# Performance work log

Measured on AMD Instinct MI355X. Metric: run time of the kernel, lower is better.

Reference implementation:

```python
"""One layer of a bidirectional hybrid encoder trunk (Hymba-style parallel head groups).

Layer (pre-RMSNorm everywhere, shared residual stream):
  x = x + 1/2 * SwiGLU_1(RMSNorm(x))                      # macaron first half-step FFN
  h = RMSNorm(x); P = h @ W_in                            # ONE combined projection
  P -> [A: q,k,v for 8 dilated-attention heads | B: q,k,v for 8 differential heads]
  A: QK-norm + partial rotary, LongNet mixture of dilated sliding windows
     (128,1),(512,4),(2048,16), centred, keys gathered by stride,
     per-pattern outputs combined by their softmax denominators
  B: QK-norm + partial rotary, differential attention softmax(Q1K1) - lam*softmax(Q2K2)
  per-head output RMS norms, concat over head groups, ONE output projection W_out
  x = x + mix
  x = x + 1/2 * SwiGLU_2(RMSNorm(x))                      # macaron second half-step FFN

Input x: (BATCH, SEQ, D_MODEL) float32. Output: (BATCH, SEQ, D_MODEL).
"""
import jax, jax.numpy as jnp
from jax import lax
import numpy as np

D_MODEL = 2048
BATCH = 2
SEQ = 4096
DEPTH = 1

HEAD_DIM = 128
MIX_WIDTH = D_MODEL
A_WIDTH = MIX_WIDTH // 2
B_WIDTH = MIX_WIDTH - A_WIDTH
A_HEADS = A_WIDTH // HEAD_DIM
B_SUB_DIM = HEAD_DIM // 2
B_HEADS = B_WIDTH // (2 * B_SUB_DIM)
B_VDIM = 2 * B_SUB_DIM
IN_WIDTH = 3 * A_WIDTH + 3 * B_WIDTH
D_FF = 5632
ROPE_THETA = 500000.0
ROPE_FRACTION = 4
DILATED_PATTERNS = ((128, 1), (512, 4), (2048, 16))
Q_BLOCK = 128
EPS = 1e-6


def rms_norm(x, g):
    x32 = x.astype(jnp.float32)
    y = x32 * lax.rsqrt(jnp.mean(x32 * x32, axis=-1, keepdims=True) + EPS)
    return (y * g.astype(jnp.float32)).astype(x.dtype)


def swiglu_ffn(x, g, w_in, w_out):
    h = rms_norm(x, g)
    gate, up = jnp.split(h @ w_in, 2, axis=-1)
    return (jax.nn.silu(gate) * up) @ w_out


def partial_rope(x):
    S, hd = x.shape[1], x.shape[-1]
    rd = hd // ROPE_FRACTION
    half = rd // 2
    inv = ROPE_THETA ** (-jnp.arange(0, rd, 2, dtype=jnp.float32) / rd)
    ang = jnp.arange(S, dtype=jnp.float32)[:, None] * inv[None, :]
    bshape = (S,) + (1,) * (x.ndim - 3) + (half,)
    cos = jnp.cos(ang).reshape(bshape).astype(x.dtype)
    sin = jnp.sin(ang).reshape(bshape).astype(x.dtype)
    x1, x2, xp = x[..., :half], x[..., half:rd], x[..., rd:]
    return jnp.concatenate([x1 * cos - x2 * sin, x2 * cos + x1 * sin, xp], axis=-1)


def dilated_offsets():
    offs = []
    for window, dil in DILATED_PATTERNS:
        half = window // (2 * dil)
        offs.append(dil * jnp.arange(-half, half + 1, dtype=jnp.int32))
    return offs


def dilated_mixture_attention(q, k, v):
    B, H, S, hd = q.shape
    scale = hd ** -0.5
    offsets = dilated_offsets()

    def block(i):
        start = i * Q_BLOCK
        qb = lax.dynamic_slice_in_dim(q, start, Q_BLOCK, axis=2)
        pos = start + jnp.arange(Q_BLOCK, dtype=jnp.int32)
        outs, lses = [], []
        for offs in offsets:
            kpos = pos[:, None] + offs[None, :]
            valid = (kpos >= 0) & (kpos < S)
            idx = jnp.clip(kpos, 0, S - 1)
            kg = k[:, :, idx]
            vg = v[:, :, idx]
            s = jnp.einsum('bhqd,bhqkd->bhqk', qb, kg).astype(jnp.float32) * scale
            s = jnp.where(valid[None, None], s, -jnp.inf)
            lse = jax.nn.logsumexp(s, axis=-1)
            p = jnp.exp(s - lse[..., None])
            outs.append(jnp.einsum('bhqk,bhqkd->bhqd', p.astype(v.dtype), vg))
            lses.append(lse)
        o = jnp.stack(outs, axis=3)
        w = jax.nn.softmax(jnp.stack(lses, axis=-1), axis=-1)
        return jnp.einsum('bhqg,bhqgd->bhqd', w.astype(v.dtype), o)

    out = lax.map(block, jnp.arange(S // Q_BLOCK))
    return out.transpose(1, 2, 0, 3, 4).reshape(B, H, S, hd)


def differential_attention(q, k, v, lam):
    B, H, S = q.shape[:3]
    scale = q.shape[-1] ** -0.5

    def block(i):
        qb = lax.dynamic_slice_in_dim(q, i * Q_BLOCK, Q_BLOCK, axis=2)
        s = jnp.einsum('bhqcd,bhkcd->bhcqk', qb, k).astype(jnp.float32) * scale
        p = jax.nn.softmax(s, axis=-1)
        a = p[:, :, 0] - lam * p[:, :, 1]
        return jnp.einsum('bhqk,bhkd->bhqd', a.astype(v.dtype), v)

    out = lax.map(block, jnp.arange(S // Q_BLOCK))
    return out.transpose(1, 2, 0, 3, 4).reshape(B, H, S, v.shape[-1])


def hybrid_layer(x, layer_idx, ffn1_norm, ffn1_w_in, ffn1_w_out, mix_norm, w_in,
                 a_q_norm, a_k_norm, b_q_norm, b_k_norm,
                 lambda_q1, lambda_k1, lambda_q2, lambda_k2,
                 a_out_norm, b_out_norm, w_out, ffn2_norm, ffn2_w_in, ffn2_w_out):
    B, S, _ = x.shape
    x = x + 0.5 * swiglu_ffn(x, ffn1_norm, ffn1_w_in, ffn1_w_out)

    h = rms_norm(x, mix_norm)
    proj = h @ w_in
    a_q, a_k, a_v, b_q, b_k, b_v = jnp.split(
        proj, np.cumsum([A_WIDTH] * 3 + [B_WIDTH] * 2).tolist(), axis=-1)

    a_q = partial_rope(rms_norm(a_q.reshape(B, S, A_HEADS, HEAD_DIM), a_q_norm))
    a_k = partial_rope(rms_norm(a_k.reshape(B, S, A_HEADS, HEAD_DIM), a_k_norm))
    a_v = a_v.reshape(B, S, A_HEADS, HEAD_DIM)
    a_o = dilated_mixture_attention(a_q.transpose(0, 2, 1, 3), a_k.transpose(0, 2, 1, 3),
                                    a_v.transpose(0, 2, 1, 3))
    a_o = rms_norm(a_o, a_out_norm)

    b_q = partial_rope(rms_norm(b_q.reshape(B, S, B_HEADS, 2, B_SUB_DIM), b_q_norm))
    b_k = partial_rope(rms_norm(b_k.reshape(B, S, B_HEADS, 2, B_SUB_DIM), b_k_norm))
    b_v = b_v.reshape(B, S, B_HEADS, B_VDIM)
    lambda_init = 0.8 - 0.6 * float(np.exp(-0.3 * layer_idx))
    lam = (jnp.exp(jnp.sum(lambda_q1.astype(jnp.float32) * lambda_k1.astype(jnp.float32)))
           - jnp.exp(jnp.sum(lambda_q2.astype(jnp.float32) * lambda_k2.astype(jnp.float32)))
           + lambda_init)
    b_o = differential_attention(b_q.transpose(0, 2, 1, 3, 4), b_k.transpose(0, 2, 1, 3, 4),
                                 b_v.transpose(0, 2, 1, 3), lam)
    b_o = rms_norm(b_o, b_out_norm) * (1.0 - lambda_init)

    mixed = jnp.concatenate([a_o.transpose(0, 2, 1, 3).reshape(B, S, A_WIDTH),
                             b_o.transpose(0, 2, 1, 3).reshape(B, S, B_WIDTH)], axis=-1)
    x = x + mixed @ w_out

    x = x + 0.5 * swiglu_ffn(x, ffn2_norm, ffn2_w_in, ffn2_w_out)
    return x


def setup_inputs(seed: int = 0) -> dict:
    key = jax.random.key(seed)
    ks = jax.random.split(key, 20)
    f32 = jnp.float32

    def nrm(k, shape, scale):
        return jax.random.normal(k, shape, f32) * scale

    def gain(k, shape):
        return 1.0 + 0.02 * jax.random.normal(k, shape, f32)

    return {
        "x": jax.random.normal(ks[0], (BATCH, SEQ, D_MODEL), f32),
        "ffn1_norm": gain(ks[1], (DEPTH, D_MODEL)),
        "ffn1_w_in": nrm(ks[2], (DEPTH, D_MODEL, 2 * D_FF), D_MODEL ** -0.5),
        "ffn1_w_out": nrm(ks[3], (DEPTH, D_FF, D_MODEL), D_FF ** -0.5),
        "mix_norm": gain(ks[4], (DEPTH, D_MODEL)),
        "w_in": nrm(ks[5], (DEPTH, D_MODEL, IN_WIDTH), D_MODEL ** -0.5),
        "a_q_norm": gain(ks[6], (DEPTH, HEAD_DIM)),
        "a_k_norm": gain(ks[7], (DEPTH, HEAD_DIM)),
        "b_q_norm": gain(ks[8], (DEPTH, B_SUB_DIM)),
        "b_k_norm": gain(ks[9], (DEPTH, B_SUB_DIM)),
        "lambda_q1": nrm(ks[10], (DEPTH, B_SUB_DIM), 0.1),
        "lambda_k1": nrm(ks[11], (DEPTH, B_SUB_DIM), 0.1),
        "lambda_q2": nrm(ks[12], (DEPTH, B_SUB_DIM), 0.1),
        "lambda_k2": nrm(ks[13], (DEPTH, B_SUB_DIM), 0.1),
        "a_out_norm": gain(ks[14], (DEPTH, HEAD_DIM)),
        "b_out_norm": gain(ks[15], (DEPTH, B_VDIM)),
        "w_out": nrm(ks[16], (DEPTH, MIX_WIDTH, D_MODEL), MIX_WIDTH ** -0.5),
        "ffn2_norm": gain(ks[17], (DEPTH, D_MODEL)),
        "ffn2_w_in": nrm(ks[18], (DEPTH, D_MODEL, 2 * D_FF), D_MODEL ** -0.5),
        "ffn2_w_out": nrm(ks[19], (DEPTH, D_FF, D_MODEL), D_FF ** -0.5),
    }


def reference(x, ffn1_norm, ffn1_w_in, ffn1_w_out, mix_norm, w_in,
              a_q_norm, a_k_norm, b_q_norm, b_k_norm,
              lambda_q1, lambda_k1, lambda_q2, lambda_k2,
              a_out_norm, b_out_norm, w_out, ffn2_norm, ffn2_w_in, ffn2_w_out):
    for l in range(DEPTH):
        x = hybrid_layer(x, l, ffn1_norm[l], ffn1_w_in[l], ffn1_w_out[l], mix_norm[l], w_in[l],
                         a_q_norm[l], a_k_norm[l], b_q_norm[l], b_k_norm[l],
                         lambda_q1[l], lambda_k1[l], lambda_q2[l], lambda_k2[l],
                         a_out_norm[l], b_out_norm[l], w_out[l],
                         ffn2_norm[l], ffn2_w_in[l], ffn2_w_out[l])
    return x
```

## Files before the change

kernel.hip:

```cpp
#include <hip/hip_runtime.h>
#include <hip/hip_cooperative_groups.h>
#include <cstdio>
#include <cstdint>
#include <cmath>
namespace cg = cooperative_groups;
__device__ __forceinline__ int lane_opaque() { unsigned z = 0u; asm volatile("" : "+v"(z)); return (int)__builtin_amdgcn_mbcnt_hi(~0u, __builtin_amdgcn_mbcnt_lo(~0u, z)); }
__device__ __forceinline__ float shflx(float v, int mask, int lane) { return __builtin_bit_cast(float, __builtin_amdgcn_ds_bpermute((lane ^ mask) << 2, __builtin_bit_cast(int, v))); }
namespace pg8 {
#define PG8_LAS __attribute__((address_space(3)))
typedef unsigned short bf16_t;
typedef short bf16x8 __attribute__((ext_vector_type(8)));
typedef float f32x4 __attribute__((ext_vector_type(4)));
typedef unsigned u32x4 __attribute__((ext_vector_type(4)));
constexpr int BM = 256, BK = 64, HALF = 128, HTB = HALF * BK * 2  , STAGE_BYTES = 8 * HTB, NXCD = 8, WGM = 8;

__host__ __device__ __forceinline__ int lds_byte(int r, int c) { const int st = (r >> 4) * 2 + (c >> 5), rr = r & 15, cc = c & 31, ob = rr * 64 + cc * 2; return st * 1024 + (ob ^ (((ob >> 9) & 1) << 5)); }
__host__ __device__ __forceinline__ void stage_rc(int b, int& R, int& C) { const int st = b / 1024, sb = b % 1024, swz = sb ^ (((sb >> 9) & 1) << 5); R = (st >> 1) * 16 + swz / 64; C = (st & 1) * 32 + (swz % 64) / 2; }
__host__ __device__ __forceinline__ int perm32(int rho) { const int n = rho >> 4, i = rho & 15; return 8 * (i >> 2) + 4 * n + (i & 3); }

struct Unit { int pm, pn; };
struct Gemm { const bf16_t* A; const bf16_t* Bt; int M, N, K, ld; };

struct StaticOrder {
    int nM, nN, nwg, G, c;
    __host__ __device__ void init(int M, int N, int G_, int c_) { nM = M / BM; nN = N / BM; nwg = nM * nN; G = G_; c = c_; }
    __host__ __device__ bool next(int i, Unit& u) const {
        const long L = (long)i * G + c; if (L >= nwg) return false;
        int wgid = (int)L; { const int q = nwg / NXCD, r = nwg % NXCD, xcd = wgid % NXCD, off = wgid / NXCD; wgid = (xcd < r ? xcd * (q + 1) : r * (q + 1) + (xcd - r) * q) + off; }
        const int nig = WGM * nN, gid = wgid / nig, fm = gid * WGM, gsz = (nM - fm) < WGM ? (nM - fm) : WGM;
        u.pm = fm + ((wgid % nig) % gsz); u.pn = (wgid % nig) / gsz; return true;
    }
    __device__ __forceinline__ void a_ready(const Unit&) const {}
    __device__ __forceinline__ void done(const Unit&) const {}
};

__device__ __forceinline__ unsigned cvt_pk_bf16(float lo, float hi) { unsigned r; asm volatile("v_cvt_pk_bf16_f32 %0, %1, %2" : "=v"(r) : "v"(lo), "v"(hi)); return r; }
typedef float f32x2 __attribute__((ext_vector_type(2)));

typedef unsigned u32x2 __attribute__((ext_vector_type(2)));
constexpr int LDK = 2176, LDQ = 6272;
__device__ __forceinline__ float fast_silu(float g) { return g * __builtin_amdgcn_rcpf(1.0f + __expf(-g)); }

struct EpiSwiGLU {
    static constexpr bool PERM = true, AFTER_DRAIN = false;
    bf16_t* O; int ldc; const float* rowss;
    __device__ __forceinline__ void operator()(f32x4 (&acc)[2][2][4][2], const Unit& u, int wr, int wc, int fr, int fq) const {
        const int row0 = u.pm * BM + wr * 64 + fr; const int col0 = u.pn * HALF + wc * 32 + 8 * fq;
        float rsv[2][4];
#pragma unroll
        for (int ai = 0; ai < 2; ++ai)
#pragma unroll
            for (int m = 0; m < 4; ++m) rsv[ai][m] = rowss ? rowss[row0 + ai * HALF + m * 16] : 0.f;
#pragma unroll
        for (int ai = 0; ai < 2; ++ai)
#pragma unroll
            for (int m = 0; m < 4; ++m) rsv[ai][m] = rowss ? __builtin_amdgcn_rsqf(rsv[ai][m] * (1.0f / 2048.0f) + 1e-6f) : 1.0f;
        asm volatile("" : "+v"(rsv[0][0]), "+v"(rsv[0][1]), "+v"(rsv[0][2]), "+v"(rsv[0][3]), "+v"(rsv[1][0]), "+v"(rsv[1][1]), "+v"(rsv[1][2]), "+v"(rsv[1][3]));
#pragma unroll
        for (int ai = 0; ai < 2; ++ai)
#pragma unroll
            for (int m = 0; m < 4; ++m) {
                const int row = row0 + ai * HALF + m * 16;
                const float rs = rsv[ai][m];
                f32x4 g0 = acc[ai][0][m][0] * rs, g1 = acc[ai][0][m][1] * rs, u0 = acc[ai][1][m][0] * rs, u1 = acc[ai][1][m][1] * rs;
                u32x4 w;
                w.x = cvt_pk_bf16(fast_silu(g0[0]) * u0[0], fast_silu(g0[1]) * u0[1]); w.y = cvt_pk_bf16(fast_silu(g0[2]) * u0[2], fast_silu(g0[3]) * u0[3]);
                w.z = cvt_pk_bf16(fast_silu(g1[0]) * u1[0], fast_silu(g1[1]) * u1[1]); w.w = cvt_pk_bf16(fast_silu(g1[2]) * u1[2], fast_silu(g1[3]) * u1[3]);
                *(u32x4*)(O + (size_t)row * ldc + col0) = w;
            }
    }
};

template <bool BASE_F32, bool WRITE_XN, bool WRITE_OUT> struct EpiResid {
    static constexpr bool PERM = false, AFTER_DRAIN = false;
    const float* base; float* out; bf16_t* xn; float* rowss; float alpha;
    __device__ __forceinline__ void operator()(f32x4 (&acc)[2][2][4][2], const Unit& u, int wr, int wc, int fr, int fq) const {
        const int row0 = u.pm * BM + wr * 64 + fr; const int col0 = u.pn * BM + wc * 32 + 4 * fq;
#pragma unroll
        for (int ai = 0; ai < 2; ++ai) {
            f32x4 bpre[4][2][2];
#pragma unroll
            for (int m = 0; m < 4; ++m) { const int row = row0 + ai * HALF + m * 16;
#pragma unroll
                for (int bj = 0; bj < 2; ++bj)
#pragma unroll
                    for (int n = 0; n < 2; ++n) {
                        if (BASE_F32) bpre[m][bj][n] = *(const f32x4*)(base + (size_t)row * 2048 + col0 + bj * HALF + n * 16);
                        else { const u32x2 w = *(const u32x2*)(xn + (size_t)row * LDK + col0 + bj * HALF + n * 16);
                               bpre[m][bj][n] = (f32x4){__builtin_bit_cast(float, w.x << 16), __builtin_bit_cast(float, w.x & 0xffff0000u), __builtin_bit_cast(float, w.y << 16), __builtin_bit_cast(float, w.y & 0xffff0000u)}; }
                    } }
#pragma unroll
            for (int m = 0; m < 4; ++m) {
                const int row = row0 + ai * HALF + m * 16; float ss = 0.f;
#pragma unroll
                for (int bj = 0; bj < 2; ++bj)
#pragma unroll
                    for (int n = 0; n < 2; ++n) {
                        const f32x4 o = bpre[m][bj][n] + acc[ai][bj][m][n] * alpha;
                        if (WRITE_OUT) *(f32x4*)(out + (size_t)row * 2048 + col0 + bj * HALF + n * 16) = o;
                        if (WRITE_XN) {
                            ss += (o[0] * o[0] + o[1] * o[1]) + (o[2] * o[2] + o[3] * o[3]);
                            u32x2 w; w.x = cvt_pk_bf16(o[0], o[1]); w.y = cvt_pk_bf16(o[2], o[3]);
                            *(u32x2*)(xn + (size_t)row * LDK + col0 + bj * HALF + n * 16) = w;
                        }
                    }
                if (WRITE_XN) { ss += shflx(ss, 16, fq * 16 + fr); ss += shflx(ss, 32, fq * 16 + fr); if (fq == 0) atomicAdd(rowss + row, ss); }
            }
            asm volatile("" ::: "memory");
        }
    }
};

struct EpiQKV {
    static constexpr bool PERM = false, AFTER_DRAIN = false;
    bf16_t* O; const float* rowss; const float* gtab;
    const float* ropeA; const float* ropeB;
    PG8_LAS float* xch;
    __device__ __forceinline__ void operator()(f32x4 (&acc)[2][2][4][2], const Unit& u, int wr, int wc, int fr, int fq) const {
        asm volatile("" : "+v"(fr), "+v"(fq));
        const int region = u.pn >> 2;
        const int row0 = u.pm * BM + wr * 64 + fr;
#pragma unroll
        for (int ai = 0; ai < 2; ++ai)
#pragma unroll
            for (int m = 0; m < 4; ++m) {
                const float rs = __builtin_amdgcn_rsqf(rowss[row0 + ai * HALF + m * 16] * (1.0f / 2048.0f) + 1e-6f);
#pragma unroll
                for (int bj = 0; bj < 2; ++bj)
#pragma unroll
                    for (int n = 0; n < 2; ++n) acc[ai][bj][m][n] = acc[ai][bj][m][n] * rs;
            }
        const bool isv = (region == 2) || (region == 5);
        if (!isv) {
            const bool isA = region < 2;
#pragma unroll
            for (int ai = 0; ai < 2; ++ai)
#pragma unroll
                for (int m = 0; m < 4; ++m)
#pragma unroll
                    for (int bj = 0; bj < 2; ++bj) {
                        const f32x4 a = acc[ai][bj][m][0], b = acc[ai][bj][m][1];
                        float s = ((a[0] * a[0] + a[1] * a[1]) + (a[2] * a[2] + a[3] * a[3])) + ((b[0] * b[0] + b[1] * b[1]) + (b[2] * b[2] + b[3] * b[3]));
                        s += shflx(s, 16, fq * 16 + fr); s += shflx(s, 32, fq * 16 + fr);
                        if (fq == 0) xch[((ai * HALF + wr * 64 + m * 16 + fr) * 2 + bj) * 4 + wc] = s;
                    }
            asm volatile("s_waitcnt lgkmcnt(0)" ::: "memory"); __builtin_amdgcn_s_barrier(); asm volatile("" ::: "memory");
            const float* gptr = gtab + (region < 2 ? region : region - 1) * 128;
            const int dbase = isA ? wc * 32 : (wc & 1) * 32;
            f32x4 gv[2]; gv[0] = *(const f32x4*)(gptr + dbase + 4 * fq); gv[1] = *(const f32x4*)(gptr + dbase + 16 + 4 * fq);
            const float qs = region == 0 ? (0.08838834764831845f * 1.4426950408889634f) : (region == 3 ? (0.125f * 1.4426950408889634f) : 1.0f);
#pragma unroll
            for (int ai = 0; ai < 2; ++ai)
#pragma unroll
                for (int m = 0; m < 4; ++m) {
                    const int rl = ai * HALF + wr * 64 + m * 16 + fr; const int spos = (u.pm * BM + rl) & 4095;
#pragma unroll
                    for (int bj = 0; bj < 2; ++bj) {
                        const f32x4 p = *(const PG8_LAS f32x4*)(xch + (rl * 2 + bj) * 4);
                        float rn;
                        if (isA) rn = __builtin_amdgcn_rsqf(((p[0] + p[1]) + (p[2] + p[3])) * (1.0f / 128.0f) + 1e-6f);
                        else rn = __builtin_amdgcn_rsqf(((wc < 2) ? (p[0] + p[1]) : (p[2] + p[3])) * (1.0f / 64.0f) + 1e-6f);
                        f32x4 v0 = acc[ai][bj][m][0] * rn * gv[0], v1 = acc[ai][bj][m][1] * rn * gv[1];
                        if (isA) {
                            if (wc == 0) {
                                const f32x4 cs = *(const f32x4*)(ropeA + spos * 16 + 4 * fq), sn = *(const f32x4*)(ropeA + 4096 * 16 + spos * 16 + 4 * fq);
                                const f32x4 x1 = v0, x2 = v1; v0 = x1 * cs - x2 * sn; v1 = x2 * cs + x1 * sn;
                            }
                        } else {
                            if ((wc & 1) == 0) {
                                const f32x4 cs = *(const f32x4*)(ropeB + spos * 8 + 4 * (fq & 1)), sn = *(const f32x4*)(ropeB + 4096 * 8 + spos * 8 + 4 * (fq & 1));
                                f32x4 pt; pt[0] = shflx(v0[0], 32, fq * 16 + fr); pt[1] = shflx(v0[1], 32, fq * 16 + fr); pt[2] = shflx(v0[2], 32, fq * 16 + fr); pt[3] = shflx(v0[3], 32, fq * 16 + fr);
                                v0 = (fq < 2) ? (v0 * cs - pt * sn) : (v0 * cs + pt * sn);
                            }
                        }
                        acc[ai][bj][m][0] = v0 * qs; acc[ai][bj][m][1] = v1 * qs;
                    }
                }
        }
        const int col0 = u.pn * BM + wc * 32 + 4 * fq;
#pragma unroll
        for (int ai = 0; ai < 2; ++ai)
#pragma unroll
            for (int m = 0; m < 4; ++m) { bf16_t* rowp = O + (size_t)(row0 + ai * HALF + m * 16) * LDQ + col0;
#pragma unroll
                for (int bj = 0; bj < 2; ++bj)
#pragma unroll
                    for (int n = 0; n < 2; ++n) { const f32x4 v = acc[ai][bj][m][n]; u32x2 w; w.x = cvt_pk_bf16(v[0], v[1]); w.y = cvt_pk_bf16(v[2], v[3]); *(u32x2*)(rowp + bj * HALF + n * 16) = w; } }
    }
};
template <class Epi, class Sched, bool ALIGN_EPI = false, bool SP2 = false>
__device__ __forceinline__ void gemm_phase(PG8_LAS unsigned char* lds, const Gemm g, const Sched& S, const Epi& E, const int wid_s) {
    const int lane_ = lane_opaque();
    const int tid = wid_s * 64 + lane_, wid = wid_s, lane = tid & 63, wr = wid >> 2, wc = wid & 3, fr = lane & 15, fq = lane >> 4;
    const int K = g.ld, nt = g.K / BK;
    unsigned voffA[2], voffB[2];
#pragma unroll
    for (int i = 0; i < 2; ++i) { int R, C; stage_rc(tid * 16 + i * 8192, R, C); const int Rb = Epi::PERM ? ((R & ~31) + perm32(R & 31)) : R;
        voffA[i] = (unsigned)(R * K + C) * 2u; voffB[i] = (unsigned)(Rb * K + C) * 2u; }
    const size_t kstep = (size_t)(BK * 2);
    const size_t hstep = (size_t)HALF * K * 2;
    const size_t tstep = 2 * hstep;
    const unsigned ldsw = (unsigned)wid * 1024u;
    const int aoff = lds_byte(wr * 64 + fr, fq * 8), boff = lds_byte(wc * 32 + fr, fq * 8);
#define PG8_SA(b, h) (((b) * 2 + (h)) * HTB)
#define PG8_SB(b, h) ((4 + (b) * 2 + (h)) * HTB)
#define PG8_STAGE(bufoff, gbase, voff) do { _Pragma("unroll") for (int _i = 0; _i < 2; ++_i) \
        __builtin_amdgcn_global_load_lds((const unsigned*)((const char*)(gbase) + (voff)[_i]), (PG8_LAS unsigned*)(lds + (bufoff) + ldsw + _i * 8192), 16, 0, 0); } while (0)
#define PG8_LDA(dst, b, h) do { _Pragma("unroll") for (int m = 0; m < 4; ++m) _Pragma("unroll") for (int k = 0; k < 2; ++k) dst[m][k] = *(const PG8_LAS bf16x8*)(lds + PG8_SA(b, h) + aoff + m * 2048 + k * 1024); } while (0)
#define PG8_LDB(dst, b, h) do { _Pragma("unroll") for (int n = 0; n < 2; ++n) _Pragma("unroll") for (int k = 0; k < 2; ++k) dst[n][k] = *(const PG8_LAS bf16x8*)(lds + PG8_SB(b, h) + boff + n * 2048 + k * 1024); } while (0)
#define PG8_MMA(ai, bj, At, Bt) do { __builtin_amdgcn_s_setprio(1); _Pragma("unroll") for (int m = 0; m < 4; ++m) _Pragma("unroll") for (int n = 0; n < 2; ++n) _Pragma("unroll") for (int k = 0; k < 2; ++k) \
        acc[ai][bj][m][n] = __builtin_amdgcn_mfma_f32_16x16x32_bf16(Bt[n][k], At[m][k], acc[ai][bj][m][n], 0, 0, 0); __builtin_amdgcn_s_setprio(0); } while (0)
#define PG8_WAIT_V(n) asm volatile("s_waitcnt vmcnt(" #n ")" ::: "memory")
#define PG8_WAIT_L(n) asm volatile("s_waitcnt lgkmcnt(" #n ")" ::: "memory")
#define PG8_BAR __builtin_amdgcn_s_barrier()
#define PG8_SCHED __builtin_amdgcn_sched_barrier(0)
    Unit cur, nxt; int ui = 0;
    if (!S.next(0, cur)) return;
    f32x4 acc[2][2][4][2];
#pragma unroll
    for (int a = 0; a < 2; ++a)
#pragma unroll
        for (int b = 0; b < 2; ++b)
#pragma unroll
            for (int m = 0; m < 4; ++m)
#pragma unroll
                for (int n = 0; n < 2; ++n) acc[a][b][m][n] = (f32x4){0.f, 0.f, 0.f, 0.f};
    bf16x8 At[4][2], B0[2][2], B1[2][2];
    const char* cA = (const char*)g.A + (size_t)cur.pm * tstep; const char* cB = (const char*)g.Bt + (size_t)cur.pn * tstep;
    S.a_ready(cur);
    if constexpr (SP2) {
        PG8_STAGE(PG8_SB(0, 0), cB, voffB); PG8_STAGE(PG8_SB(0, 1), cB + hstep, voffB); PG8_STAGE(PG8_SA(0, 0), cA, voffA); PG8_STAGE(PG8_SA(0, 1), cA + hstep, voffA);
        if (wr == 1) PG8_BAR;
        PG8_WAIT_V(2); PG8_BAR;
        PG8_STAGE(PG8_SB(1, 0), cB + kstep, voffB); PG8_STAGE(PG8_SA(1, 0), cA + kstep, voffA); PG8_STAGE(PG8_SB(1, 1), cB + hstep + kstep, voffB);
        PG8_WAIT_V(6); PG8_BAR;
    } else {
        PG8_STAGE(PG8_SB(0, 0), cB, voffB); PG8_STAGE(PG8_SA(0, 0), cA, voffA); PG8_STAGE(PG8_SB(0, 1), cB + hstep, voffB); PG8_STAGE(PG8_SA(0, 1), cA + hstep, voffA);
        if (wr == 1) PG8_BAR;
        PG8_WAIT_V(4); PG8_BAR;
        PG8_STAGE(PG8_SB(1, 0), cB + kstep, voffB); PG8_STAGE(PG8_SA(1, 0), cA + kstep, voffA); PG8_STAGE(PG8_SB(1, 1), cB + hstep + kstep, voffB);
        PG8_WAIT_V(6); PG8_BAR;
    }
    for (;;) {
        const bool has_next = S.next(ui + 1, nxt);
        const char* nA = has_next ? (const char*)g.A + (size_t)nxt.pm * tstep : cA; const char* nB = has_next ? (const char*)g.Bt + (size_t)nxt.pn * tstep : cB;
        for (int t = 0; t < nt; t += 2) {
            const bool last = (t == nt - 2);
            const char* a1 = cA + (size_t)(t + 1) * kstep;
            const char* a2 = last ? nA : cA + (size_t)(t + 2) * kstep; const char* b2 = last ? nB : cB + (size_t)(t + 2) * kstep;
            const char* a3 = a2 + kstep; const char* b3 = b2 + kstep;
            if (last && has_next) S.a_ready(nxt);
            if constexpr (SP2) {
            PG8_LDB(B0, 0, 0); PG8_LDB(B1, 0, 1); PG8_SCHED; PG8_LDA(At, 0, 0); PG8_STAGE(PG8_SA(1, 1), a1 + hstep, voffA);
            PG8_WAIT_V(8); PG8_WAIT_L(0); PG8_BAR; PG8_MMA(0, 0, At, B0); PG8_MMA(0, 1, At, B1); PG8_BAR; PG8_SCHED;
            PG8_LDA(At, 0, 1); PG8_STAGE(PG8_SB(0, 0), b2, voffB); PG8_STAGE(PG8_SB(0, 1), b2 + hstep, voffB); PG8_STAGE(PG8_SA(0, 0), a2, voffA);
            PG8_WAIT_V(8); PG8_WAIT_L(0); PG8_BAR; PG8_MMA(1, 0, At, B0); PG8_MMA(1, 1, At, B1); PG8_BAR; PG8_SCHED;
            PG8_LDB(B0, 1, 0); PG8_LDB(B1, 1, 1); PG8_SCHED; PG8_LDA(At, 1, 0); PG8_STAGE(PG8_SA(0, 1), a2 + hstep, voffA);
            PG8_WAIT_V(8); PG8_WAIT_L(0); PG8_BAR; PG8_MMA(0, 0, At, B0); PG8_MMA(0, 1, At, B1); PG8_BAR; PG8_SCHED;
            PG8_LDA(At, 1, 1); PG8_STAGE(PG8_SB(1, 0), b3, voffB); PG8_STAGE(PG8_SB(1, 1), b3 + hstep, voffB); PG8_STAGE(PG8_SA(1, 0), a3, voffA);
            PG8_WAIT_V(8); PG8_WAIT_L(0); PG8_BAR; PG8_MMA(1, 0, At, B0); PG8_MMA(1, 1, At, B1); PG8_BAR; PG8_SCHED;
            } else {
            PG8_LDB(B0, 0, 0); PG8_SCHED; PG8_LDA(At, 0, 0); PG8_STAGE(PG8_SA(1, 1), a1 + hstep, voffA);
            PG8_WAIT_L(8); PG8_BAR; PG8_WAIT_L(0); PG8_MMA(0, 0, At, B0); PG8_BAR; PG8_SCHED;
            PG8_LDB(B1, 0, 1); PG8_STAGE(PG8_SB(0, 0), b2, voffB);
            PG8_BAR; PG8_WAIT_L(0); PG8_MMA(0, 1, At, B1); PG8_BAR;
            PG8_LDA(At, 0, 1); PG8_STAGE(PG8_SA(0, 0), a2, voffA);
            PG8_BAR; PG8_WAIT_L(0); PG8_MMA(1, 0, At, B0); PG8_BAR; PG8_SCHED;
            PG8_STAGE(PG8_SB(0, 1), b2 + hstep, voffB);
            PG8_WAIT_V(6); PG8_BAR; PG8_MMA(1, 1, At, B1); PG8_BAR;
            PG8_LDB(B0, 1, 0); PG8_SCHED; PG8_LDA(At, 1, 0); PG8_STAGE(PG8_SA(0, 1), a2 + hstep, voffA);
            PG8_WAIT_L(8); PG8_BAR; PG8_WAIT_L(0); PG8_MMA(0, 0, At, B0); PG8_BAR; PG8_SCHED;
            PG8_LDB(B1, 1, 1); PG8_STAGE(PG8_SB(1, 0), b3, voffB);
            PG8_BAR; PG8_WAIT_L(0); PG8_MMA(0, 1, At, B1); PG8_BAR;
            PG8_LDA(At, 1, 1); PG8_STAGE(PG8_SA(1, 0), a3, voffA);
            PG8_BAR; PG8_WAIT_L(0); PG8_MMA(1, 0, At, B0); PG8_BAR; PG8_SCHED;
            PG8_STAGE(PG8_SB(1, 1), b3 + hstep, voffB);
            PG8_WAIT_V(6); PG8_BAR; PG8_MMA(1, 1, At, B1); PG8_BAR;
            }
        }
        if constexpr (ALIGN_EPI) { if (wr == 0) PG8_BAR; }
        if constexpr (!Epi::AFTER_DRAIN) { E(acc, cur, wr, wc, fr, fq); S.done(cur); }
        if (!has_next) break;
#pragma unroll
        for (int a = 0; a < 2; ++a)
#pragma unroll
            for (int b = 0; b < 2; ++b)
#pragma unroll
                for (int m = 0; m < 4; ++m)
#pragma unroll
                    for (int n = 0; n < 2; ++n) acc[a][b][m][n] = (f32x4){0.f, 0.f, 0.f, 0.f};
        cur = nxt; cA = nA; cB = nB; ++ui;
        if constexpr (ALIGN_EPI) { if (wr == 1) PG8_BAR; }
    }
    PG8_WAIT_V(0);
    if constexpr (!ALIGN_EPI) { if (wr == 0) PG8_BAR; }
    PG8_BAR;
    if constexpr (Epi::AFTER_DRAIN) { E.fused(acc, cur, wr, wc, fr, fq, lds, wid, lane); S.done(cur); }
#undef PG8_SA
#undef PG8_SB
#undef PG8_STAGE
#undef PG8_LDA
#undef PG8_LDB
#undef PG8_MMA
#undef PG8_WAIT_V
#undef PG8_WAIT_L
#undef PG8_BAR
#undef PG8_SCHED
}
}

namespace att {
#define LAS __attribute__((address_space(3)))
typedef unsigned short bf16_t;
typedef short bf16x8 __attribute__((ext_vector_type(8)));
typedef short s16x4 __attribute__((ext_vector_type(4)));
typedef short v4i16_t __attribute__((ext_vector_type(4)));
typedef float f32x16 __attribute__((ext_vector_type(16)));
typedef float f32x4 __attribute__((ext_vector_type(4)));
typedef unsigned u32x4 __attribute__((ext_vector_type(4)));
typedef unsigned u32x2 __attribute__((ext_vector_type(2)));
typedef float f32x2_t __attribute__((ext_vector_type(2))); typedef __bf16 bf16x2_t __attribute__((ext_vector_type(2)));
constexpr int SEQ = 4096, INW = 6272, DMODEL = 2176;
constexpr int KP = 272, VP = 320;
constexpr int DIFF_TILE = 128 * KP + 128 * VP;
constexpr int DIL_WAVE = 32 * KP + 32 * VP;
__device__ __forceinline__ unsigned cvtpk(float lo, float hi) { f32x2_t v = {lo, hi}; bf16x2_t b = __builtin_convertvector(v, bf16x2_t); return __builtin_bit_cast(unsigned, b); }
__device__ __forceinline__ int crow(int r, int hi) { return (r & 3) + 8 * (r >> 2) + 4 * hi; }
__device__ __forceinline__ s16x4 vtr(const LAS char* p) { return __builtin_bit_cast(s16x4, __builtin_amdgcn_ds_read_tr16_b64_v4i16((LAS v4i16_t*)p)); }
__device__ __forceinline__ bf16x8 packp(const f32x16& p, int s) {
    u32x4 w; w.x = cvtpk(p[8 * s], p[8 * s + 1]); w.y = cvtpk(p[8 * s + 2], p[8 * s + 3]); w.z = cvtpk(p[8 * s + 4], p[8 * s + 5]); w.w = cvtpk(p[8 * s + 6], p[8 * s + 7]);
    return __builtin_bit_cast(bf16x8, w);
}
#define MFMA32(a, b, c) __builtin_amdgcn_mfma_f32_32x32x16_bf16((a), (b), (c), 0, 0, 0)

__device__ __forceinline__ void diff_unit(LAS char* lds, const bf16_t* QKV, bf16_t* MIX, int b, int h, int qblk, float lam, float negM, const float* g_bout, int tid, int wid, int lane) {
    const int c = wid >> 2, r32 = lane & 31, hh = lane >> 5, cb = (lane >> 4) & 1, q_ = (lane & 15) >> 2, p_ = lane & 3;
    const size_t rowbase = (size_t)b * SEQ; const int q0 = qblk * 128 + (wid & 3) * 32;
    bf16x8 qf[4];
    { const bf16_t* qp = QKV + (rowbase + q0 + r32) * INW + 3072 + h * 128 + c * 64 + 8 * hh;
#pragma unroll
      for (int ks = 0; ks < 4; ++ks) qf[ks] = *(const bf16x8*)(qp + 16 * ks); }
    const int srow = tid >> 4, sch = tid & 15;
    const bf16_t* kg = QKV + (rowbase + srow) * INW + 4096 + h * 128 + sch * 8;
    const bf16_t* vg = kg + 1024;
    LAS char* kst = lds + srow * KP + sch * 16; LAS char* vst = lds + 128 * KP + srow * VP + sch * 16;
    f32x16 o[4];
#pragma unroll
    for (int i = 0; i < 4; ++i)
#pragma unroll
        for (int r = 0; r < 16; ++r) o[i][r] = 0.f;
    float lsum = 0.f;
    f32x16 negm;
#pragma unroll
    for (int r = 0; r < 16; ++r) negm[r] = negM;
    u32x4 kr[4], vr[4];
#pragma unroll
    for (int i = 0; i < 4; ++i) { kr[i] = *(const u32x4*)(kg + (size_t)(32 * i) * INW); vr[i] = *(const u32x4*)(vg + (size_t)(32 * i) * INW); }
#pragma unroll
    for (int i = 0; i < 4; ++i) { *(LAS u32x4*)(kst + 32 * i * KP) = kr[i]; *(LAS u32x4*)(vst + 32 * i * VP) = vr[i]; }
    __syncthreads();
    const int NT = SEQ / 128;
    const LAS char* kread = lds + r32 * KP + (c * 64 + 8 * hh) * 2;
    const LAS char* vread = lds + 128 * KP + (4 * hh + q_) * VP + (16 * cb + 4 * p_) * 2;
    for (int t = 0; t < NT; ++t) {
        const int cur = (t & 1) * DIFF_TILE, nxt = DIFF_TILE - cur;
        const size_t go = (size_t)(t + 1) * 128 * INW; const bool more = t + 1 < NT;
        if (more) {
#pragma unroll
            for (int i = 0; i < 4; ++i) kr[i] = *(const u32x4*)(kg + go + (size_t)(32 * i) * INW); }
        f32x16 pA0 = negm, pA1 = negm, pB0 = negm, pB1 = negm;
#pragma unroll
        for (int ks = 0; ks < 4; ++ks) {
            const bf16x8 k0 = *(const LAS bf16x8*)(kread + cur + ks * 32), k1 = *(const LAS bf16x8*)(kread + cur + 32 * KP + ks * 32);
            pA0 = MFMA32(k0, qf[ks], pA0); pA1 = MFMA32(k1, qf[ks], pA1);
        }
#pragma unroll
        for (int ks = 0; ks < 4; ++ks) {
            const bf16x8 k0 = *(const LAS bf16x8*)(kread + cur + 64 * KP + ks * 32), k1 = *(const LAS bf16x8*)(kread + cur + 96 * KP + ks * 32);
            pB0 = MFMA32(k0, qf[ks], pB0); pB1 = MFMA32(k1, qf[ks], pB1);
        }
        if (more) {
#pragma unroll
            for (int i = 0; i < 4; ++i) *(LAS u32x4*)(kst + nxt + 32 * i * KP) = kr[i];
#pragma unroll
            for (int i = 0; i < 4; ++i) kr[i] = *(const u32x4*)(vg + go + (size_t)(32 * i) * INW); }
        float sa = 0.f, sb = 0.f;
#pragma unroll
        for (int r = 0; r < 16; ++r) { pA0[r] = __builtin_amdgcn_exp2f(pA0[r]); pA1[r] = __builtin_amdgcn_exp2f(pA1[r]); sa += pA0[r]; sb += pA1[r]; }
        bf16x8 pf[4]; pf[0] = packp(pA0, 0); pf[1] = packp(pA0, 1); pf[2] = packp(pA1, 0); pf[3] = packp(pA1, 1);
#pragma unroll
        for (int kst4 = 0; kst4 < 4; ++kst4)
#pragma unroll
            for (int db = 0; db < 4; ++db) {
                const LAS char* a = vread + cur + kst4 * 16 * VP + db * 64;
                const s16x4 lo = vtr(a), hi = vtr(a + 8 * VP);
                const bf16x8 vf = __builtin_shufflevector(lo, hi, 0, 1, 2, 3, 4, 5, 6, 7);
                o[db] = MFMA32(vf, pf[kst4], o[db]);
            }
#pragma unroll
        for (int r = 0; r < 16; ++r) { pB0[r] = __builtin_amdgcn_exp2f(pB0[r]); pB1[r] = __builtin_amdgcn_exp2f(pB1[r]); sa += pB0[r]; sb += pB1[r]; }
        lsum += sa + sb;
        pf[0] = packp(pB0, 0); pf[1] = packp(pB0, 1); pf[2] = packp(pB1, 0); pf[3] = packp(pB1, 1);
#pragma unroll
        for (int kst4 = 0; kst4 < 4; ++kst4)
#pragma unroll
            for (int db = 0; db < 4; ++db) {
                const LAS char* a = vread + cur + (64 + kst4 * 16) * VP + db * 64;
                const s16x4 lo = vtr(a), hi = vtr(a + 8 * VP);
                const bf16x8 vf = __builtin_shufflevector(lo, hi, 0, 1, 2, 3, 4, 5, 6, 7);
                o[db] = MFMA32(vf, pf[kst4], o[db]);
            }
        if (more) {
#pragma unroll
            for (int i = 0; i < 4; ++i) *(LAS u32x4*)(vst + nxt + 32 * i * VP) = kr[i]; }
        __syncthreads();
    }
    const int lane_e = lane_opaque();
    lsum += shflx(lsum, 32, lane_e);
    float inv = 1.0f / lsum; if (c == 1) inv *= lam;
    const int r32e = lane_e & 31, hhe = lane_e >> 5;
    LAS float* X = (LAS float*)lds + (wid & 3) * 4096;
    if (c == 1) {
#pragma unroll
        for (int db = 0; db < 4; ++db)
#pragma unroll
            for (int r = 0; r < 16; ++r) X[(db * 32 + crow(r, hhe)) * 32 + r32e] = o[db][r] * inv;
    }
    __syncthreads();
    if (c == 0) {
        float ss = 0.f;
#pragma unroll
        for (int db = 0; db < 4; ++db)
#pragma unroll
            for (int r = 0; r < 16; ++r) { const float v = o[db][r] * inv - X[(db * 32 + crow(r, hhe)) * 32 + r32e]; o[db][r] = v; ss += v * v; }
        ss += shflx(ss, 32, lane_e);
        const float rn = __builtin_amdgcn_rsqf(ss * (1.0f / 128.0f) + 1e-6f) * 0.8f;
        bf16_t* op = MIX + (rowbase + q0 + r32e) * DMODEL + 1024 + h * 128;
#pragma unroll
        for (int db = 0; db < 4; ++db)
#pragma unroll
            for (int g4 = 0; g4 < 4; ++g4) { const int d0 = db * 32 + 8 * g4 + 4 * hhe; const f32x4 gg = *(const f32x4*)(g_bout + d0);
                u32x2 w; w.x = cvtpk(o[db][4 * g4] * rn * gg[0], o[db][4 * g4 + 1] * rn * gg[1]); w.y = cvtpk(o[db][4 * g4 + 2] * rn * gg[2], o[db][4 * g4 + 3] * rn * gg[3]);
                *(u32x2*)(op + d0) = w; }
    }
    __syncthreads();
}

__device__ __forceinline__ void dil_unit(LAS char* wl, const bf16_t* QKV, bf16_t* MIX, int b, int h, int r16, int ib, float negM, const float* g_aout, int lane) {
    const int r32 = lane & 31, hh = lane >> 5, cb = (lane >> 4) & 1, q_ = (lane & 15) >> 2, p_ = lane & 3;
    const size_t rowbase = (size_t)b * SEQ;
    const int tq = r16 + 16 * (32 * ib + r32);
    bf16x8 qf[8];
    { const bf16_t* qp = QKV + (rowbase + tq) * INW + h * 128 + 8 * hh;
#pragma unroll
      for (int ks = 0; ks < 8; ++ks) qf[ks] = *(const bf16x8*)(qp + 16 * ks); }
    f32x16 o[4];
#pragma unroll
    for (int i = 0; i < 4; ++i)
#pragma unroll
        for (int r = 0; r < 16; ++r) o[i][r] = 0.f;
    float lsum = 0.f;
    f32x16 negm;
#pragma unroll
    for (int r = 0; r < 16; ++r) negm[r] = negM;
    const int lrow = lane >> 4, lch = lane & 15;
    const bf16_t* kvg = QKV + rowbase * INW + 1024 + h * 128 + lch * 8;
    LAS char* kst = wl + lrow * KP + lch * 16; LAS char* vst = wl + 32 * KP + lrow * VP + lch * 16;
    const LAS char* kread = wl + r32 * KP + 8 * hh * 2;
    const LAS char* vread = wl + 32 * KP + (4 * hh + q_) * VP + (16 * cb + 4 * p_) * 2;
    int klo0, khi0, klo1, khi1, klo2, khi2;
    { const int bq = 32 * ib;               int lo_i = bq - 64; if (lo_i < 0) lo_i = 0; klo0 = lo_i >> 5; khi0 = (bq + 31 + 64) >> 5;      if (khi0 > 7) khi0 = 7; }
    { const int bq = (r16 >> 2) + 128 * ib; int lo_i = bq - 64; if (lo_i < 0) lo_i = 0; klo1 = lo_i >> 5; khi1 = (bq + 31 * 4 + 64) >> 5;  if (khi1 > 31) khi1 = 31; }
    { const int bq = r16 + 512 * ib;        int lo_i = bq - 64; if (lo_i < 0) lo_i = 0; klo2 = lo_i >> 5; khi2 = (bq + 31 * 16 + 64) >> 5; if (khi2 > 127) khi2 = 127; }
    int pat = 0, kb = klo0;
    u32x4 kr[8], vr[8];
#define DIL_LOAD(PAT, KB) do { const int sh_ = 4 - 2 * (PAT); const int rc_ = r16 & ((1 << sh_) - 1); \
        _Pragma("unroll") for (int i = 0; i < 8; ++i) { const int tok = rc_ + ((32 * (KB) + lrow + 4 * i) << sh_); const bf16_t* gp = kvg + (size_t)tok * INW; kr[i] = *(const u32x4*)gp; vr[i] = *(const u32x4*)(gp + 1024); } } while (0)
    DIL_LOAD(pat, kb);
    for (;;) {
#pragma unroll
        for (int i = 0; i < 8; ++i) { *(LAS u32x4*)(kst + 4 * i * KP) = kr[i]; *(LAS u32x4*)(vst + 4 * i * VP) = vr[i]; }
        __builtin_amdgcn_fence(__ATOMIC_RELEASE, "wavefront"); __builtin_amdgcn_wave_barrier(); __builtin_amdgcn_fence(__ATOMIC_ACQUIRE, "wavefront");
        const int cpat = pat, ckb = kb;
        { const int hi_c = pat == 0 ? khi0 : (pat == 1 ? khi1 : khi2);
          if (kb < hi_c) ++kb; else { ++pat; kb = pat == 1 ? klo1 : klo2; } }
        const bool more = pat < 3;
        if (more) DIL_LOAD(pat, kb);
        const int sh = 4 - 2 * cpat, sq = 16 >> sh;
        const int qi = (r16 >> sh) + sq * 32 * ib + sq * r32;
        f32x16 p = negm;
#pragma unroll
        for (int ks = 0; ks < 8; ++ks) { const bf16x8 kf = *(const LAS bf16x8*)(kread + ks * 32); p = MFMA32(kf, qf[ks], p); }
        float sa = 0.f;
#pragma unroll
        for (int r = 0; r < 16; ++r) { const int dl = 32 * ckb + crow(r, hh) - qi; const float e = __builtin_amdgcn_exp2f(p[r]); const float pv = (dl <= 64 && dl >= -64) ? e : 0.f; p[r] = pv; sa += pv; }
        lsum += sa;
        bf16x8 pf[2]; pf[0] = packp(p, 0); pf[1] = packp(p, 1);
#pragma unroll
        for (int s = 0; s < 2; ++s)
#pragma unroll
            for (int db = 0; db < 4; ++db) {
                const LAS char* a = vread + s * 16 * VP + db * 64;
                const s16x4 lo = vtr(a), hi = vtr(a + 8 * VP);
                const bf16x8 vf = __builtin_shufflevector(lo, hi, 0, 1, 2, 3, 4, 5, 6, 7);
                o[db] = MFMA32(vf, pf[s], o[db]);
            }
        __builtin_amdgcn_fence(__ATOMIC_RELEASE, "wavefront"); __builtin_amdgcn_wave_barrier(); __builtin_amdgcn_fence(__ATOMIC_ACQUIRE, "wavefront");
        if (!more) break;
    }
#undef DIL_LOAD
    lsum += shflx(lsum, 32, lane);
    const float inv = 1.0f / lsum; float ss = 0.f;
#pragma unroll
    for (int db = 0; db < 4; ++db)
#pragma unroll
        for (int r = 0; r < 16; ++r) { const float v = o[db][r] * inv; o[db][r] = v; ss += v * v; }
    ss += shflx(ss, 32, lane);
    const float rn = __builtin_amdgcn_rsqf(ss * (1.0f / 128.0f) + 1e-6f);
    bf16_t* op = MIX + (rowbase + tq) * DMODEL + h * 128;
#pragma unroll
    for (int db = 0; db < 4; ++db)
#pragma unroll
        for (int g4 = 0; g4 < 4; ++g4) { const int d0 = db * 32 + 8 * g4 + 4 * hh; const f32x4 gg = *(const f32x4*)(g_aout + d0);
            u32x2 w; w.x = cvtpk(o[db][4 * g4] * rn * gg[0], o[db][4 * g4 + 1] * rn * gg[1]); w.y = cvtpk(o[db][4 * g4 + 2] * rn * gg[2], o[db][4 * g4 + 3] * rn * gg[3]);
            *(u32x2*)(op + d0) = w; }
}
}

constexpr int NWAVES = 8;
constexpr int DM = 2048, NBATCH = 2, SEQ = 4096, MROWS = NBATCH * SEQ, DFF = 5632, INW = 6144;
constexpr size_t MiB = 1u << 20;
constexpr size_t WS_CTL = 0;
constexpr size_t OFF_GTAB = 1 * MiB - 4096;
constexpr size_t OFF_RS0 = 917504;
constexpr size_t OFF_BAR = 983040, BAR_BYTES = 16384;
constexpr size_t OFF_RS1 = 0, OFF_RS2 = 32768, OFF_ROPEA = 65536, OFF_ROPEB = OFF_ROPEA + 2 * 4096 * 16 * 4;
constexpr int LDK = pg8::LDK, LDQ = pg8::LDQ;
constexpr size_t WS_W1A = 1 * MiB, WS_W1B = WS_W1A + 47 * MiB, WS_WIN = WS_W1B + 22 * MiB, WS_WOUT = WS_WIN + 26 * MiB, WS_W2A = WS_WOUT + 9 * MiB, WS_W2B = WS_W2A + 47 * MiB;
constexpr size_t WS_XN = WS_W2B + 22 * MiB;
constexpr size_t WS_ACT = WS_XN + 34 * MiB;
constexpr size_t WS_MIX = WS_ACT + 98 * MiB;
constexpr size_t WS_END = WS_MIX + 34 * MiB;
constexpr int LDS_BYTES = 155648;
constexpr int XCH_OFF = 131072;
static_assert((size_t)11264 * LDK * 2 <= 47 * MiB && (size_t)6144 * LDK * 2 <= 26 * MiB && (size_t)2048 * LDK * 2 <= 9 * MiB && (size_t)8192 * LDK * 2 <= 34 * MiB && (size_t)8192 * LDQ * 2 <= 98 * MiB && att::INW == LDQ && att::DMODEL == LDK, "ws map");
static_assert(att::DIL_WAVE * 8 <= LDS_BYTES - 64 && 3456 * 4 <= BAR_BYTES && 2 * att::DIFF_TILE <= LDS_BYTES - 64 && XCH_OFF + 8192 <= LDS_BYTES, "LDS map");

#define LAS __attribute__((address_space(3)))
typedef unsigned short bf16;
typedef unsigned v4u __attribute__((ext_vector_type(4)));
typedef unsigned v2u __attribute__((ext_vector_type(2)));
typedef float f32x4 __attribute__((ext_vector_type(4)));
__device__ __forceinline__ unsigned f2bf(float f) { unsigned u = __builtin_bit_cast(unsigned, f); return (u + 0x7fffu + ((u >> 16) & 1u)) >> 16; }
__device__ __forceinline__ unsigned pk2(float lo, float hi) { return f2bf(lo) | (f2bf(hi) << 16); }
__device__ __forceinline__ float wave_sum(float v, int lane) {
#pragma unroll
    for (int o = 1; o < 64; o <<= 1) v += shflx(v, o, lane);
    return v;
}
__device__ __forceinline__ float wave_max(float v, int lane) {
#pragma unroll
    for (int o = 1; o < 64; o <<= 1) v = fmaxf(v, shflx(v, o, lane));
    return v;
}
template <bool GLU> __device__ __forceinline__ void tr_load(const float* W, int N, int item, int lane, f32x4 (&v)[8], const float* gk) {
    const int nblk = N / 32, kb = item / nblk, nb = item % nblk, k0 = 64 * kb, n0 = 32 * nb;
    const float* src = W + (size_t)(k0 + (lane >> 3)) * N + n0 + 4 * (lane & 7);
#pragma unroll
    for (int i = 0; i < 8; ++i) v[i] = __builtin_nontemporal_load((const f32x4*)(src + (size_t)(8 * i) * N));
    if (gk) {
#pragma unroll
        for (int i = 0; i < 8; ++i) v[i] = v[i] * gk[k0 + (lane >> 3) + 8 * i]; }
}
template <bool GLU> __device__ __forceinline__ void tr_store(int K, int N, bf16* WT, int ldw, LAS float* scr, int item, int lane, const f32x4 (&v)[8]) {
    const int nblk = N / 32, kb = item / nblk, nb = item % nblk, k0 = 64 * kb, n0 = 32 * nb;
    int r0 = n0;
    if (GLU) { const int half = N / 2; r0 = n0 < half ? (n0 >> 7) * 256 + (n0 & 127) : ((n0 - half) >> 7) * 256 + 128 + ((n0 - half) & 127); }
    const int rg = lane >> 3, c4 = lane & 7;
#pragma unroll
    for (int i = 0; i < 8; ++i) { LAS float* d = scr + (8 * i + rg) * 33 + 4 * c4; d[0] = v[i][0]; d[1] = v[i][1]; d[2] = v[i][2]; d[3] = v[i][3]; }
    asm volatile("s_waitcnt lgkmcnt(0)" ::: "memory");
    const int c = lane & 7;
#pragma unroll
    for (int j = 0; j < 4; ++j) { const int n = (lane >> 3) + 8 * j; const LAS float* s = scr + (8 * c) * 33 + n;
        v4u o; o.x = pk2(s[0 * 33], s[1 * 33]); o.y = pk2(s[2 * 33], s[3 * 33]); o.z = pk2(s[4 * 33], s[5 * 33]); o.w = pk2(s[6 * 33], s[7 * 33]);
        *(v4u*)(WT + (size_t)(r0 + n) * ldw + k0 + 8 * c) = o; }
    asm volatile("s_waitcnt lgkmcnt(0)" ::: "memory");
}
template <bool GLU, int NIF> __device__ __forceinline__ void tr_matrix(const float* W, int K, int N, bf16* WT, int ldw, LAS float* scr, int gw, int NGW, int lane, const float* gk) {
    const int nitems = (K / 64) * (N / 32);
    for (int it = gw; it < nitems; it += NIF * NGW) {
        f32x4 v[NIF][8];
#pragma unroll
        for (int j = 0; j < NIF; ++j) if (it + j * NGW < nitems) tr_load<GLU>(W, N, it + j * NGW, lane, v[j], gk);
#pragma unroll
        for (int j = 0; j < NIF; ++j) if (it + j * NGW < nitems) tr_store<GLU>(K, N, WT, ldw, scr, it + j * NGW, lane, v[j]);
    }
}

#define XB_TMO      128
#define XB_XCNT(j)  (256  + 64 * (j))
#define XB_XSUB(j)  (1280 + 64 * (j))
#define XB_XGEN(j)  (2304 + 64 * (j))
#define XB_TOP      3328
#define XB_TOPGEN   3392
#define XCD_BAR_WORDS 3456
#define XB_SPIN_CAP (1u << 18)

__device__ __forceinline__ unsigned xb_ld(unsigned* p)              { return __hip_atomic_load(p, __ATOMIC_RELAXED, __HIP_MEMORY_SCOPE_AGENT); }
__device__ __forceinline__ unsigned xb_add(unsigned* p, unsigned v) { return __hip_atomic_fetch_add(p, v, __ATOMIC_RELAXED, __HIP_MEMORY_SCOPE_AGENT); }
__device__ __forceinline__ unsigned xb_xcc_id() { return (unsigned)__builtin_amdgcn_s_getreg((3 << 11) | 20) & 0xFu; }
#define XB_SPIN(cond, bar) do { unsigned _sp = 0; while (cond) { __builtin_amdgcn_s_sleep(1); \
    if ((++_sp & 255u) == 0u) { if (xb_ld(&(bar)[XB_TMO])) break; if (_sp > XB_SPIN_CAP) { atomicAdd(&(bar)[XB_TMO], 1u); break; } } } } while (0)

struct XcdBarrier {
    unsigned* bar; unsigned x; int wid;
    volatile LAS unsigned* st;
};

__device__ __forceinline__ bool xb_lane0() { return lane_opaque() == 0; }
__device__ __forceinline__ XcdBarrier xcd_barrier_post(unsigned* bar, volatile LAS unsigned* st, int wid) {
    XcdBarrier b; b.bar = bar; b.x = xb_xcc_id(); b.st = st; b.wid = wid;
    if (wid == 0 && xb_lane0()) (void)xb_add(&bar[XB_XCNT(b.x)], 1u);
    return b;
}
__device__ __forceinline__ void xcd_barrier_complete(unsigned* bar, unsigned x, unsigned& nloc, unsigned& nx) {
    const unsigned G = gridDim.x * gridDim.y * gridDim.z;
    unsigned sum, cnt, mine, sp = 0u;
    for (;;) {
        sum = 0u; cnt = 0u; mine = 0u;
#pragma unroll
        for (unsigned j = 0; j < 16; ++j) { const unsigned c = xb_ld(&bar[XB_XCNT(j)]); sum += c; cnt += (c > 0u) ? 1u : 0u; mine = (j == x) ? c : mine; }
        if (sum == G) break;
        __builtin_amdgcn_s_sleep(1);
        if ((++sp & 255u) == 0u) { if (xb_ld(&bar[XB_TMO])) break; if (sp > XB_SPIN_CAP) { atomicAdd(&bar[XB_TMO], 1u); break; } }
    }
    nloc = mine > 0u ? mine : 1u; nx = cnt > 0u ? cnt : 1u;
}

__device__ __forceinline__ void xcd_barrier(const XcdBarrier& b) {
    asm volatile("s_waitcnt vmcnt(0)" ::: "memory");
    __syncthreads();
    if (b.wid == 0 && xb_lane0()) {
        unsigned* bar = b.bar;
        __builtin_amdgcn_s_waitcnt(0);
        unsigned nloc = b.st[0], nx = b.st[1];
        if (nloc == 0u) { xcd_barrier_complete(bar, b.x, nloc, nx); b.st[0] = nloc; b.st[1] = nx; }
        const unsigned old = xb_add(&bar[XB_XSUB(b.x)], 1u);
        const unsigned gen = old / nloc;
        if (old + 1u == (gen + 1u) * nloc) {
            __builtin_amdgcn_fence(__ATOMIC_RELEASE, "agent");
            asm volatile("s_waitcnt vmcnt(0)" ::: "memory");
            const unsigned og = xb_add(&bar[XB_TOP], 1u);
            const unsigned tg = og / nx;
            if (og + 1u == (tg + 1u) * nx) xb_add(&bar[XB_TOPGEN], 1u);
            else XB_SPIN(xb_ld(&bar[XB_TOPGEN]) == tg, bar);
            __builtin_amdgcn_fence(__ATOMIC_ACQUIRE, "agent");
            xb_add(&bar[XB_XGEN(b.x)], 1u);
            asm volatile("s_waitcnt vmcnt(0)" ::: "memory");
        } else {
            XB_SPIN(xb_ld(&bar[XB_XGEN(b.x)]) == gen, bar);
            __builtin_amdgcn_fence(__ATOMIC_ACQUIRE, "agent");
            asm volatile("s_waitcnt vmcnt(0)" ::: "memory");
// ... 172 lines not shown
```

Measured before the change: 1.499 ms.

## Software-pipeline dilated attention K/V loads and hoist rope table loads in QKV epilogue

```diff
diff --git a/kernel.hip b/kernel.hip
--- a/kernel.hip
+++ b/kernel.hip
@@ -116,8 +116,8 @@
     bf16_t* O; const float* rowss; const float* gtab;
     const float* ropeA; const float* ropeB;
     PG8_LAS float* xch;
-    __device__ __forceinline__ void operator()(f32x4 (&acc)[2][2][4][2], const Unit& u, int wr, int wc, int fr, int fq) const {
-        asm volatile("" : "+v"(fr), "+v"(fq));
+    __device__ __forceinline__ void operator()(f32x4 (&acc)[2][2][4][2], const Unit& u, int wr, int wc, int, int) const {
+        const int lane_q = lane_opaque(), fr = lane_q & 15, fq = lane_q >> 4;
         const int region = u.pn >> 2;
         const int row0 = u.pm * BM + wr * 64 + fr;
 #pragma unroll
@@ -133,6 +133,7 @@
         const bool isv = (region == 2) || (region == 5);
         if (!isv) {
             const bool isA = region < 2;
+            const bool do_rope = isA ? (wc == 0) : ((wc & 1) == 0);
 #pragma unroll
             for (int ai = 0; ai < 2; ++ai)
 #pragma unroll
@@ -150,10 +151,17 @@
             f32x4 gv[2]; gv[0] = *(const f32x4*)(gptr + dbase + 4 * fq); gv[1] = *(const f32x4*)(gptr + dbase + 16 + 4 * fq);
             const float qs = region == 0 ? (0.08838834764831845f * 1.4426950408889634f) : (region == 3 ? (0.125f * 1.4426950408889634f) : 1.0f);
 #pragma unroll
-            for (int ai = 0; ai < 2; ++ai)
+            for (int ai = 0; ai < 2; ++ai) {
+                f32x4 csv[4], snv[4];
+                if (do_rope) {
+#pragma unroll
+                    for (int m = 0; m < 4; ++m) { const int spos = (u.pm * BM + ai * HALF + wr * 64 + m * 16 + fr) & 4095;
+                        const float* rp = isA ? ropeA + spos * 16 + 4 * fq : ropeB + spos * 8 + 4 * (fq & 1);
+                        csv[m] = *(const f32x4*)rp; snv[m] = *(const f32x4*)(rp + (isA ? 4096 * 16 : 4096 * 8)); }
+                }
 #pragma unroll
                 for (int m = 0; m < 4; ++m) {
-                    const int rl = ai * HALF + wr * 64 + m * 16 + fr; const int spos = (u.pm * BM + rl) & 4095;
+                    const int rl = ai * HALF + wr * 64 + m * 16 + fr;
 #pragma unroll
                     for (int bj = 0; bj < 2; ++bj) {
                         const f32x4 p = *(const PG8_LAS f32x4*)(xch + (rl * 2 + bj) * 4);
@@ -162,13 +170,13 @@
                         else rn = __builtin_amdgcn_rsqf(((wc < 2) ? (p[0] + p[1]) : (p[2] + p[3])) * (1.0f / 64.0f) + 1e-6f);
                         f32x4 v0 = acc[ai][bj][m][0] * rn * gv[0], v1 = acc[ai][bj][m][1] * rn * gv[1];
                         if (isA) {
-                            if (wc == 0) {
-                                const f32x4 cs = *(const f32x4*)(ropeA + spos * 16 + 4 * fq), sn = *(const f32x4*)(ropeA + 4096 * 16 + spos * 16 + 4 * fq);
+                            if (do_rope) {
+                                const f32x4 cs = csv[m], sn = snv[m];
                                 const f32x4 x1 = v0, x2 = v1; v0 = x1 * cs - x2 * sn; v1 = x2 * cs + x1 * sn;
                             }
                         } else {
-                            if ((wc & 1) == 0) {
-                                const f32x4 cs = *(const f32x4*)(ropeB + spos * 8 + 4 * (fq & 1)), sn = *(const f32x4*)(ropeB + 4096 * 8 + spos * 8 + 4 * (fq & 1));
+                            if (do_rope) {
+                                const f32x4 cs = csv[m], sn = snv[m];
                                 f32x4 pt; pt[0] = shflx(v0[0], 32, fq * 16 + fr); pt[1] = shflx(v0[1], 32, fq * 16 + fr); pt[2] = shflx(v0[2], 32, fq * 16 + fr); pt[3] = shflx(v0[3], 32, fq * 16 + fr);
                                 v0 = (fq < 2) ? (v0 * cs - pt * sn) : (v0 * cs + pt * sn);
                             }
@@ -176,6 +184,8 @@
                         acc[ai][bj][m][0] = v0 * qs; acc[ai][bj][m][1] = v1 * qs;
                     }
                 }
+                asm volatile("" ::: "memory");
+            }
         }
         const int col0 = u.pn * BM + wc * 32 + 4 * fq;
 #pragma unroll
@@ -474,23 +484,36 @@
     { const int bq = r16 + 512 * ib;        int lo_i = bq - 64; if (lo_i < 0) lo_i = 0; klo2 = lo_i >> 5; khi2 = (bq + 31 * 16 + 64) >> 5; if (khi2 > 127) khi2 = 127; }
     int pat = 0, kb = klo0;
     u32x4 kr[8], vr[8];
-#define DIL_LOAD(PAT, KB) do { const int sh_ = 4 - 2 * (PAT); const int rc_ = r16 & ((1 << sh_) - 1); \
-        _Pragma("unroll") for (int i = 0; i < 8; ++i) { const int tok = rc_ + ((32 * (KB) + lrow + 4 * i) << sh_); const bf16_t* gp = kvg + (size_t)tok * INW; kr[i] = *(const u32x4*)gp; vr[i] = *(const u32x4*)(gp + 1024); } } while (0)
-    DIL_LOAD(pat, kb);
+#define DIL_LOADK(PAT, KB) do { const int sh_ = 4 - 2 * (PAT); const int rc_ = r16 & ((1 << sh_) - 1); \
+        _Pragma("unroll") for (int i = 0; i < 8; ++i) { const int tok = rc_ + ((32 * (KB) + lrow + 4 * i) << sh_); kr[i] = *(const u32x4*)(kvg + (size_t)tok * INW); } } while (0)
+#define DIL_LOADV(PAT, KB) do { const int sh_ = 4 - 2 * (PAT); const int rc_ = r16 & ((1 << sh_) - 1); \
+        _Pragma("unroll") for (int i = 0; i < 8; ++i) { const int tok = rc_ + ((32 * (KB) + lrow + 4 * i) << sh_); vr[i] = *(const u32x4*)(kvg + (size_t)tok * INW + 1024); } } while (0)
+#define DIL_ADV() do { const int hi_c = pat == 0 ? khi0 : (pat == 1 ? khi1 : khi2); if (kb < hi_c) ++kb; else { ++pat; kb = pat == 1 ? klo1 : klo2; } } while (0)
+#define DIL_WFENCE() do { __builtin_amdgcn_fence(__ATOMIC_RELEASE, "wavefront"); __builtin_amdgcn_wave_barrier(); __builtin_amdgcn_fence(__ATOMIC_ACQUIRE, "wavefront"); } while (0)
+#define DIL_S(P) do { P = negm; _Pragma("unroll") for (int ks = 0; ks < 8; ++ks) { const bf16x8 kf = *(const LAS bf16x8*)(kread + ks * 32); P = MFMA32(kf, qf[ks], P); } } while (0)
+    int cpat = pat, ckb = kb;
+    DIL_LOADK(pat, kb); DIL_LOADV(pat, kb);
+#pragma unroll
+    for (int i = 0; i < 8; ++i) { *(LAS u32x4*)(kst + 4 * i * KP) = kr[i]; *(LAS u32x4*)(vst + 4 * i * VP) = vr[i]; }
+    DIL_ADV();
+    bool have1 = pat < 3;
+    int npat = pat, nkb = kb;
+    if (have1) { DIL_LOADK(pat, kb); DIL_LOADV(pat, kb); DIL_ADV(); }
+    DIL_WFENCE();
+    f32x16 p, pn;
+    DIL_S(p);
     for (;;) {
-#pragma unroll
-        for (int i = 0; i < 8; ++i) { *(LAS u32x4*)(kst + 4 * i * KP) = kr[i]; *(LAS u32x4*)(vst + 4 * i * VP) = vr[i]; }
-        __builtin_amdgcn_fence(__ATOMIC_RELEASE, "wavefront"); __builtin_amdgcn_wave_barrier(); __builtin_amdgcn_fence(__ATOMIC_ACQUIRE, "wavefront");
-        const int cpat = pat, ckb = kb;
-        { const int hi_c = pat == 0 ? khi0 : (pat == 1 ? khi1 : khi2);
-          if (kb < hi_c) ++kb; else { ++pat; kb = pat == 1 ? klo1 : klo2; } }
-        const bool more = pat < 3;
-        if (more) DIL_LOAD(pat, kb);
+        const bool have2 = have1 && pat < 3;
+        if (have1) {
+            DIL_WFENCE();
+#pragma unroll
+            for (int i = 0; i < 8; ++i) *(LAS u32x4*)(kst + 4 * i * KP) = kr[i];
+            if (have2) DIL_LOADK(pat, kb);
+            DIL_WFENCE();
+            DIL_S(pn);
+        }
         const int sh = 4 - 2 * cpat, sq = 16 >> sh;
         const int qi = (r16 >> sh) + sq * 32 * ib + sq * r32;
-        f32x16 p = negm;
-#pragma unroll
-        for (int ks = 0; ks < 8; ++ks) { const bf16x8 kf = *(const LAS bf16x8*)(kread + ks * 32); p = MFMA32(kf, qf[ks], p); }
         float sa = 0.f;
 #pragma unroll
         for (int r = 0; r < 16; ++r) { const int dl = 32 * ckb + crow(r, hh) - qi; const float e = __builtin_amdgcn_exp2f(p[r]); const float pv = (dl <= 64 && dl >= -64) ? e : 0.f; p[r] = pv; sa += pv; }
@@ -505,10 +528,20 @@
                 const bf16x8 vf = __builtin_shufflevector(lo, hi, 0, 1, 2, 3, 4, 5, 6, 7);
                 o[db] = MFMA32(vf, pf[s], o[db]);
             }
-        __builtin_amdgcn_fence(__ATOMIC_RELEASE, "wavefront"); __builtin_amdgcn_wave_barrier(); __builtin_amdgcn_fence(__ATOMIC_ACQUIRE, "wavefront");
-        if (!more) break;
-    }
-#undef DIL_LOAD
+        if (!have1) break;
+        DIL_WFENCE();
+#pragma unroll
+        for (int i = 0; i < 8; ++i) *(LAS u32x4*)(vst + 4 * i * VP) = vr[i];
+        if (have2) DIL_LOADV(pat, kb);
+        DIL_WFENCE();
+        p = pn; cpat = npat; ckb = nkb; npat = pat; nkb = kb; have1 = have2;
+        if (have2) DIL_ADV();
+    }
+#undef DIL_LOADK
+#undef DIL_LOADV
+#undef DIL_ADV
+#undef DIL_WFENCE
+#undef DIL_S
     lsum += shflx(lsum, 32, lane);
     const float inv = 1.0f / lsum; float ss = 0.f;
 #pragma unroll
```

New measurement: 1.495 ms. About the same (-0.3%).
